# Kernel tuning notes

Measured on AMD Instinct MI355X. Metric: run time of the kernel, lower is better.

## Reference

```python
"""Bidirectional hybrid encoder trunk: DEPTH layers, each with parallel head groups
(bidirectional chunked gated DeltaNet | bidirectional Hawk RG-LRU) sharing one combined
input projection and one output projection, followed by a ConvGLU channel mixer and a
Gemma-3n style gated per-layer input embedding, then a final RMSNorm.
Inputs: x (BATCH, SEQ, D_MODEL), p (DEPTH, BATCH, SEQ, PLE_DIM), weights stacked over DEPTH.
Output: (BATCH, SEQ, D_MODEL).
"""
import math
import jax, jax.numpy as jnp
from jax import lax


D_MODEL = 1024
BATCH = 32
SEQ = 2048
DEPTH = 4

D_MIX = D_MODEL
DN_HEADS = 4
DN_HEAD_DIM = 128
DN_WIDTH = DN_HEADS * DN_HEAD_DIM
LRU_WIDTH = D_MIX - DN_WIDTH
LRU_BLOCKS = 8
LRU_BLOCK = LRU_WIDTH // LRU_BLOCKS
LRU_C = 8.0
SHORT_CONV = 4
SHORT_CONV_LEFT = 2
FFN_CONV = 3
FFN_CONV_LEFT = 1
D_FF = 2816
PLE_DIM = 256
CHUNK = 64
EPS = 1e-6

Q_OFF = 0
K_OFF = DN_WIDTH
V_OFF = 2 * DN_WIDTH
Z_OFF = 3 * DN_WIDTH
BETA_OFF = 4 * DN_WIDTH
ALPHA_OFF = BETA_OFF + 2 * DN_HEADS
LX_OFF = ALPHA_OFF + 2 * DN_HEADS
LG_OFF = LX_OFF + LRU_WIDTH
IN_COLS = LG_OFF + LRU_WIDTH


def rmsnorm(x, g):
    x32 = x.astype(jnp.float32)
    y = x32 * lax.rsqrt(jnp.mean(x32 * x32, axis=-1, keepdims=True) + EPS)
    return (y * g.astype(jnp.float32)).astype(x.dtype)


def l2norm(x):
    x32 = x.astype(jnp.float32)
    return (x32 * lax.rsqrt(jnp.sum(x32 * x32, axis=-1, keepdims=True) + EPS)).astype(x.dtype)


def dwconv(x, w, left):
    k = w.shape[0]
    s = x.shape[1]
    xp = jnp.pad(x, ((0, 0), (left, k - 1 - left), (0, 0)))
    out = xp[:, 0:s] * w[0]
    for j in range(1, k):
        out = out + xp[:, j:j + s] * w[j]
    return out


def flip(t):
    return jnp.flip(t, axis=1)


def gated_delta_chunked(q, k, v, g, beta):
    B, S, H, Dk = q.shape
    Dv = v.shape[-1]
    N = S // CHUNK
    f32 = jnp.float32

    def chunks(t):
        t = t.astype(f32).reshape((B, N, CHUNK) + t.shape[2:])
        return jnp.moveaxis(t, 3, 1)

    qc = chunks(q) * (Dk ** -0.5)
    kc, vc, gc, bc = chunks(k), chunks(v), chunks(g), chunks(beta)
    gcum = jnp.cumsum(gc, axis=-1)
    idx = jnp.arange(CHUNK)
    incl = idx[:, None] >= idx[None, :]
    strict = idx[:, None] > idx[None, :]
    decay = jnp.exp(jnp.where(incl, gcum[..., :, None] - gcum[..., None, :], -jnp.inf))
    kb = kc * bc[..., None]
    a_mat = jnp.where(strict, jnp.einsum('bhnid,bhnjd->bhnij', kb, kc) * decay, 0.0)
    rhs = jnp.concatenate([vc * bc[..., None], kb * jnp.exp(gcum)[..., None]], axis=-1)
    sol = lax.linalg.triangular_solve(a_mat, rhs, left_side=True, lower=True, unit_diagonal=True)
    u, w = sol[..., :Dv], sol[..., Dv:]
    attn = jnp.einsum('bhnid,bhnjd->bhnij', qc, kc) * decay
    glast = gcum[..., -1:]
    q_dec = qc * jnp.exp(gcum)[..., None]
    k_dec = kc * jnp.exp(glast - gcum)[..., None]
    cdec = jnp.exp(glast[..., 0])
    xs = tuple(jnp.moveaxis(t, 2, 0) for t in (q_dec, k_dec, w, u, attn, cdec))

    def step(state, inp):
        qd, kd, wi, ui, ai, cd = inp
        v_new = ui - jnp.einsum('bhcd,bhde->bhce', wi, state)
        o = jnp.einsum('bhcd,bhde->bhce', qd, state) + jnp.einsum('bhij,bhje->bhie', ai, v_new)
        state = state * cd[..., None, None] + jnp.einsum('bhcd,bhce->bhde', kd, v_new)
        return state, o

    state0 = jnp.zeros((B, H, Dk, Dv), f32)
    _, o = lax.scan(step, state0, xs)
    o = jnp.transpose(o, (1, 0, 3, 2, 4)).reshape(B, S, H, Dv)
    return o.astype(v.dtype)


def rglru(x, wa, ba, wx, bx, lam):
    B, S, W = x.shape
    xr = x.reshape(B, S, LRU_BLOCKS, LRU_BLOCK)
    r = jax.nn.sigmoid(jnp.einsum('bsnc,ncd->bsnd', xr, wa).reshape(B, S, W) + ba)
    ig = jax.nn.sigmoid(jnp.einsum('bsnc,ncd->bsnd', xr, wx).reshape(B, S, W) + bx)
    log_a = -LRU_C * r.astype(jnp.float32) * jax.nn.softplus(-lam.astype(jnp.float32))
    a = jnp.exp(log_a)
    b = jnp.sqrt(-jnp.expm1(2.0 * log_a)) * (ig * x).astype(jnp.float32)

    def combine(e1, e2):
        a1, b1 = e1
        a2, b2 = e2
        return a1 * a2, a2 * b1 + b2

    _, h = lax.associative_scan(combine, (a, b), axis=1)
    return h.astype(x.dtype)


def setup_inputs(seed: int = 0) -> dict:
    key = jax.random.key(seed)
    ks = iter(jax.random.split(key, 32))
    f32 = jnp.float32

    def nrm(shape, scale):
        return scale * jax.random.normal(next(ks), shape, f32)

    def gain(shape):
        return 1.0 + nrm(shape, 0.02)

    L, H = DEPTH, DN_HEADS
    x = nrm((BATCH, SEQ, D_MODEL), 1.0)
    p = nrm((DEPTH, BATCH, SEQ, PLE_DIM), 1.0)
    norm1_g = gain((L, D_MODEL))
    w_in = nrm((L, D_MODEL, IN_COLS), D_MODEL ** -0.5)
    dn_conv_w = nrm((L, SHORT_CONV, 3 * DN_WIDTH), SHORT_CONV ** -0.5)
    dn_a_log = jnp.log(jax.random.uniform(next(ks), (L, 2, H), f32, 1.0, 16.0))
    dt = jnp.exp(jax.random.uniform(next(ks), (L, 2, H), f32, math.log(1e-3), math.log(1e-1)))
    dn_dt_bias = dt + jnp.log(-jnp.expm1(-dt))
    dn_norm_g = gain((L, DN_HEAD_DIM))
    lru_conv_w = nrm((L, SHORT_CONV, LRU_WIDTH), SHORT_CONV ** -0.5)
    lru_conv_b = nrm((L, LRU_WIDTH), 0.02)
    lru_wa = nrm((L, 2, LRU_BLOCKS, LRU_BLOCK, LRU_BLOCK), LRU_BLOCK ** -0.5)
    lru_ba = nrm((L, 2, LRU_WIDTH), 0.02)
    lru_wx = nrm((L, 2, LRU_BLOCKS, LRU_BLOCK, LRU_BLOCK), LRU_BLOCK ** -0.5)
    lru_bx = nrm((L, 2, LRU_WIDTH), 0.02)
    a0 = jax.random.uniform(next(ks), (L, 2, LRU_WIDTH), f32, 0.9, 0.999) ** (1.0 / LRU_C)
    lru_lambda = jnp.log(a0) - jnp.log1p(-a0)
    lru_norm_g = gain((L, LRU_WIDTH))
    w_out = nrm((L, D_MIX, D_MODEL), D_MIX ** -0.5)
    norm2_g = gain((L, D_MODEL))
    ffn_wg = nrm((L, D_MODEL, D_FF), D_MODEL ** -0.5)
    ffn_wu = nrm((L, D_MODEL, D_FF), D_MODEL ** -0.5)
    ffn_conv_w = nrm((L, FFN_CONV, D_FF), FFN_CONV ** -0.5)
    ffn_conv_b = nrm((L, D_FF), 0.02)
    ffn_wd = nrm((L, D_FF, D_MODEL), D_FF ** -0.5)
    ple_norm_g = gain((L, D_MODEL))
    ple_wg = nrm((L, D_MODEL, D_MODEL), D_MODEL ** -0.5)
    ple_bg = nrm((L, D_MODEL), 0.02)
    ple_wp = nrm((L, PLE_DIM, D_MODEL), PLE_DIM ** -0.5)
    final_g = gain((D_MODEL,))
    return {'x': x, 'p': p, 'norm1_g': norm1_g, 'w_in': w_in, 'dn_conv_w': dn_conv_w,
            'dn_a_log': dn_a_log, 'dn_dt_bias': dn_dt_bias, 'dn_norm_g': dn_norm_g,
            'lru_conv_w': lru_conv_w, 'lru_conv_b': lru_conv_b, 'lru_wa': lru_wa, 'lru_ba': lru_ba,
            'lru_wx': lru_wx, 'lru_bx': lru_bx, 'lru_lambda': lru_lambda, 'lru_norm_g': lru_norm_g,
            'w_out': w_out, 'norm2_g': norm2_g, 'ffn_wg': ffn_wg, 'ffn_wu': ffn_wu,
            'ffn_conv_w': ffn_conv_w, 'ffn_conv_b': ffn_conv_b, 'ffn_wd': ffn_wd,
            'ple_norm_g': ple_norm_g, 'ple_wg': ple_wg, 'ple_bg': ple_bg, 'ple_wp': ple_wp,
            'final_g': final_g}


def reference(x, p, norm1_g, w_in, dn_conv_w, dn_a_log, dn_dt_bias, dn_norm_g,
              lru_conv_w, lru_conv_b, lru_wa, lru_ba, lru_wx, lru_bx, lru_lambda, lru_norm_g,
              w_out, norm2_g, ffn_wg, ffn_wu, ffn_conv_w, ffn_conv_b, ffn_wd,
              ple_norm_g, ple_wg, ple_bg, ple_wp, final_g):
    B, S, _ = x.shape
    H, Dh = DN_HEADS, DN_HEAD_DIM
    r = x
    for i in range(DEPTH):
        h = rmsnorm(r, norm1_g[i])
        proj = h @ w_in[i]
        qkv = jax.nn.silu(dwconv(proj[..., Q_OFF:Z_OFF], dn_conv_w[i], SHORT_CONV_LEFT))
        q = l2norm(qkv[..., Q_OFF:K_OFF].reshape(B, S, H, Dh))
        k = l2norm(qkv[..., K_OFF:V_OFF].reshape(B, S, H, Dh))
        v = qkv[..., V_OFF:Z_OFF].reshape(B, S, H, Dh)
        z = proj[..., Z_OFF:BETA_OFF].reshape(B, S, H, Dh)
        beta = jax.nn.sigmoid(proj[..., BETA_OFF:ALPHA_OFF].reshape(B, S, 2, H))
        alpha = proj[..., ALPHA_OFF:LX_OFF].reshape(B, S, 2, H).astype(jnp.float32)
        g = -jnp.exp(dn_a_log[i].astype(jnp.float32)) * jax.nn.softplus(alpha + dn_dt_bias[i].astype(jnp.float32))
        o_f = gated_delta_chunked(q, k, v, g[:, :, 0], beta[:, :, 0])
        o_b = flip(gated_delta_chunked(flip(q), flip(k), flip(v), flip(g[:, :, 1]), flip(beta[:, :, 1])))
        dn_out = (rmsnorm(o_f + o_b, dn_norm_g[i]) * jax.nn.silu(z)).reshape(B, S, DN_WIDTH)
        xc = dwconv(proj[..., LX_OFF:LG_OFF], lru_conv_w[i], SHORT_CONV_LEFT) + lru_conv_b[i]
        h_f = rglru(xc, lru_wa[i, 0], lru_ba[i, 0], lru_wx[i, 0], lru_bx[i, 0], lru_lambda[i, 0])
        h_b = flip(rglru(flip(xc), lru_wa[i, 1], lru_ba[i, 1], lru_wx[i, 1], lru_bx[i, 1], lru_lambda[i, 1]))
        lru_out = rmsnorm(jax.nn.gelu(proj[..., LG_OFF:IN_COLS]) * (h_f + h_b), lru_norm_g[i])
        r = r + jnp.concatenate([dn_out, lru_out], axis=-1) @ w_out[i]
        h2 = rmsnorm(r, norm2_g[i])
        gate = dwconv(h2 @ ffn_wg[i], ffn_conv_w[i], FFN_CONV_LEFT) + ffn_conv_b[i]
        r = r + (jax.nn.gelu(gate) * (h2 @ ffn_wu[i])) @ ffn_wd[i]
        pg = jax.nn.sigmoid(rmsnorm(r, ple_norm_g[i]) @ ple_wg[i] + ple_bg[i])
        r = r + pg * (p[i] @ ple_wp[i])
    return rmsnorm(r, final_g)
```

## Files before the change

kernel.hip:

```cpp
#include <hip/hip_runtime.h>
#include <hip/hip_cooperative_groups.h>
#include <cstdio>
#include <cstdint>
namespace cg = cooperative_groups;

#define LAS __attribute__((address_space(3)))
typedef unsigned short bf16_t;
typedef short bf16x8 __attribute__((ext_vector_type(8)));
typedef short s16x4 __attribute__((ext_vector_type(4)));
typedef float f32x2 __attribute__((ext_vector_type(2)));
typedef float f32x4 __attribute__((ext_vector_type(4)));
typedef float f32x16 __attribute__((ext_vector_type(16)));
typedef unsigned u32x4 __attribute__((ext_vector_type(4)));
typedef unsigned u32x2 __attribute__((ext_vector_type(2)));
typedef __bf16 bfx2_t __attribute__((ext_vector_type(2)));

constexpr int M_TOK = 65536, DM = 1024, SEQ = 2048, NB = 32, NL = 4;
constexpr int FF = 2816, PLE = 256, INC = 3088;
constexpr float EPS = 1e-6f;

constexpr size_t MiB = 1u << 20;
constexpr size_t WS_SS = 0;
constexpr size_t WS_WIN = 4 * MiB;
constexpr size_t WS_WOUT = WS_WIN + 26 * MiB;
// ... 358 lines not shown
__device__ __forceinline__ void prologue(PT pt, LAS unsigned char* lds, int gw, int NGW, int lane, int wave) {
    asm volatile("" : "+v"(lane));
    unsigned char* ws = pws(pt);
    { u32x4* z = (u32x4*)((u64*)(ws + WS_SSP) + M_TOK); const size_t n4 = (size_t)12 * M_TOK / 2;
      for (size_t i = (size_t)gw * 64 + lane; i < n4; i += (size_t)NGW * 64) z[i] = (u32x4){0u, 0u, 0u, 0u}; }
    for (int l = 0; l < NL; ++l) { u32x4* z = (u32x4*)((bf16_t*)(ws + WS_WIN) + ((size_t)l * 3328 + 2064) * 1024); const int n4 = 240 * 1024 / 8;
        for (int i = gw * 64 + lane; i < n4; i += NGW * 64) z[i] = (u32x4){0u, 0u, 0u, 0u}; }
    LAS float* scr = (LAS float*)(lds + wave * 16384);
    constexpr int I_IN = 16 * 97, I_OUT = 16 * 32, I_G = 16 * 88, I_D = 44 * 32, I_PG = 16 * 32, I_PP = 4 * 32, I_LA = 32;
    constexpr int PER_L = I_IN + I_OUT + 2 * I_G + I_D + I_PG + I_PP + 2 * I_LA;
    for (int it = gw; it < NL * PER_L; it += NGW) {
        const int l = it / PER_L; int r = it % PER_L;
        if (r < I_IN) { tr_item(pin(pt, I_WIN) + (size_t)l * DM * INC, DM, INC, (bf16_t*)(ws + WS_WIN) + (size_t)l * 3328 * 1024, 1024, pin(pt, I_N1G) + l * DM, RmIn(), scr, r, lane); continue; } r -= I_IN;
        if (r < I_OUT) { tr_item(pin(pt, I_WOUT) + (size_t)l * DM * DM, DM, DM, (bf16_t*)(ws + WS_WOUT) + (size_t)l * DM * DM, 1024, nullptr, RmId(), scr, r, lane); continue; } r -= I_OUT;
        if (r < I_G) { tr_item(pin(pt, I_FWG) + (size_t)l * DM * FF, DM, FF, (bf16_t*)(ws + WS_WG) + (size_t)l * FF * DM, 1024, pin(pt, I_N2G) + l * DM, RmId(), scr, r, lane); continue; } r -= I_G;
        if (r < I_G) { tr_item(pin(pt, I_FWU) + (size_t)l * DM * FF, DM, FF, (bf16_t*)(ws + WS_WU) + (size_t)l * FF * DM, 1024, pin(pt, I_N2G) + l * DM, RmId(), scr, r, lane); continue; } r -= I_G;
        if (r < I_D) { tr_item(pin(pt, I_FWD) + (size_t)l * FF * DM, FF, DM, (bf16_t*)(ws + WS_WD) + (size_t)l * DM * FF, FF, nullptr, RmId(), scr, r, lane); continue; } r -= I_D;
        if (r < I_PG) { tr_item(pin(pt, I_PWG) + (size_t)l * DM * DM, DM, DM, (bf16_t*)(ws + WS_WPG) + (size_t)l * DM * DM, 1024, pin(pt, I_PNG) + l * DM, RmId(), scr, r, lane); continue; } r -= I_PG;
        if (r < I_PP) { tr_item(pin(pt, I_PWP) + (size_t)l * PLE * DM, PLE, DM, (bf16_t*)(ws + WS_WP) + (size_t)l * DM * PLE, PLE, nullptr, RmId(), scr, r, lane); continue; } r -= I_PP;
        { const int gate = r / I_LA; r %= I_LA; const int mat = r >> 1, sub = r & 1;
          const float* src = pin(pt, gate ? I_LWX : I_LWA) + ((size_t)l * 16 + mat) * 4096;
          bf16_t* dst = (bf16_t*)(ws + WS_WAT) + (((size_t)l * 16 + mat) * 2 + gate) * 4096;
          tr_item(src, 64, 64, dst, 64, nullptr, RmId(), scr, sub, lane); }
    }
    const float* x = pin(pt, I_X); bf16_t* rb = (bf16_t*)(ws + WS_RB); u64* ss0 = (u64*)(ws + WS_SSP);
    for (int m = gw; m < M_TOK; m += NGW) { const f32x4* xr = (const f32x4*)(x + (size_t)m * DM) + lane; u32x2* o = (u32x2*)(rb + (size_t)m * DM) + lane; float s = 0.f;
#pragma unroll
        for (int j = 0; j < 4; ++j) { const f32x4 v = xr[64 * j]; s += (v[0] * v[0] + v[1] * v[1]) + (v[2] * v[2] + v[3] * v[3]); o[64 * j] = pk4(v); }
#pragma unroll
        for (int o2 = 1; o2 < 64; o2 <<= 1) s += __shfl_xor(s, o2);
        if (lane == 0) ss0[m] = ss_fix(s); }
}

__device__ __forceinline__ void lru_wave(PT pt, LAS unsigned char* wl, int wi, int layer, int lane) {
    asm volatile("" : "+v"(lane));
    unsigned char* ws = pws(pt);
    const int dq = wi & 3, n = (wi >> 2) & 7, dir = (wi >> 5) & 1, b = wi >> 6;
    const int fr = lane & 15, fq = lane >> 4;
    LAS unsigned char* XC = wl; LAS float* CW = (LAS float*)(wl + 2048);
#pragma unroll
    for (int tap = 0; tap < 4; ++tap) CW[tap * 64 + lane] = pin(pt, I_LCW)[((size_t)layer * 4 + tap) * 512 + 64 * n + lane];
    CW[256 + lane] = pin(pt, I_LCB)[(size_t)layer * 512 + 64 * n + lane];
    const bf16_t* wbase = (const bf16_t*)(ws + WS_WAT) + ((((size_t)layer * 2 + dir) * 8 + n) * 2) * 4096;
    bf16x8 Ba[2], Bx[2];
#pragma unroll
    for (int ks = 0; ks < 2; ++ks) { Ba[ks] = *(const bf16x8*)(wbase + (16 * dq + fr) * 64 + 32 * ks + 8 * fq); Bx[ks] = *(const bf16x8*)(wbase + 4096 + (16 * dq + fr) * 64 + 32 * ks + 8 * fq); }
    const int dch = 64 * n + 16 * dq + fr; const size_t pidx = ((size_t)layer * 2 + dir) * 512 + dch;
    const float ba = pin(pt, I_LBA)[pidx], bx = pin(pt, I_LBX)[pidx], sp8 = 8.0f * softplus_f(-pin(pt, I_LAM)[pidx]);
    const bf16_t* plx = (const bf16_t*)(ws + WS_PLX) + (size_t)b * SEQ * 512 + 64 * n;
    bf16_t* hout = (bf16_t*)(ws + (dir ? WS_HB : WS_HF)) + (size_t)b * SEQ * 512 + dch;
    const int ti = lane >> 2, cq = lane & 3;
    LDS_FENCE();
    float hprev = 0.f;
    for (int sc = 0; sc < 128; ++sc) {
        { const int tt = dir ? (SEQ - 1 - (16 * sc + ti)) : (16 * sc + ti);
          f32x4 xa[4];
#pragma unroll
          for (int q = 0; q < 4; ++q) xa[q] = *(const LAS f32x4*)(CW + 256 + 16 * cq + 4 * q);
#pragma unroll
          for (int tap = 0; tap < 4; ++tap) { const int t2 = tt + tap - 2;
              if (t2 >= 0 && t2 < SEQ) { const u32x4 x0 = *(const u32x4*)(plx + (size_t)t2 * 512 + 16 * cq), x1 = *(const u32x4*)(plx + (size_t)t2 * 512 + 16 * cq + 8);
                  const f32x4 w0 = *(const LAS f32x4*)(CW + tap * 64 + 16 * cq), w1 = *(const LAS f32x4*)(CW + tap * 64 + 16 * cq + 4), w2 = *(const LAS f32x4*)(CW + tap * 64 + 16 * cq + 8), w3 = *(const LAS f32x4*)(CW + tap * 64 + 16 * cq + 12);
                  xa[0][0] += w0[0] * bflo(x0.x); xa[0][1] += w0[1] * bfhi(x0.x); xa[0][2] += w0[2] * bflo(x0.y); xa[0][3] += w0[3] * bfhi(x0.y);
                  xa[1][0] += w1[0] * bflo(x0.z); xa[1][1] += w1[1] * bfhi(x0.z); xa[1][2] += w1[2] * bflo(x0.w); xa[1][3] += w1[3] * bfhi(x0.w);
                  xa[2][0] += w2[0] * bflo(x1.x); xa[2][1] += w2[1] * bfhi(x1.x); xa[2][2] += w2[2] * bflo(x1.y); xa[2][3] += w2[3] * bfhi(x1.y);
                  xa[3][0] += w3[0] * bflo(x1.z); xa[3][1] += w3[1] * bfhi(x1.z); xa[3][2] += w3[2] * bflo(x1.w); xa[3][3] += w3[3] * bfhi(x1.w); } }
          u32x4 o0, o1; o0.x = pk2(xa[0][0], xa[0][1]); o0.y = pk2(xa[0][2], xa[0][3]); o0.z = pk2(xa[1][0], xa[1][1]); o0.w = pk2(xa[1][2], xa[1][3]);
          o1.x = pk2(xa[2][0], xa[2][1]); o1.y = pk2(xa[2][2], xa[2][3]); o1.z = pk2(xa[3][0], xa[3][1]); o1.w = pk2(xa[3][2], xa[3][3]);
          *(LAS u32x4*)(XC + swz64(ti, 16 * cq)) = o0; *(LAS u32x4*)(XC + swz64(ti, 16 * cq + 8)) = o1; }
        LDS_FENCE();
        const bf16x8 A0 = *(const LAS bf16x8*)(XC + swz64(fr, 8 * fq)), A1 = *(const LAS bf16x8*)(XC + swz64(fr, 32 + 8 * fq));
        f32x4 ca = {0.f, 0.f, 0.f, 0.f}, cx = {0.f, 0.f, 0.f, 0.f};
        ca = MFMA16(A0, Ba[0], ca); ca = MFMA16(A1, Ba[1], ca); cx = MFMA16(A0, Bx[0], cx); cx = MFMA16(A1, Bx[1], cx);
        float Ac[4], Hc[4];
#pragma unroll
        for (int jj = 0; jj < 4; ++jj) { const float xv = bf2f(*(const LAS unsigned short*)(XC + swz64(4 * fq + jj, 16 * dq + fr)));
            const float r = sigm(ca[jj] + ba), ig = sigm(cx[jj] + bx), a = fexp(-r * sp8);
            const float bt = sqrtf(fmaxf(1.0f - a * a, 0.f)) * ig * xv;
            Hc[jj] = jj ? (a * Hc[jj - 1] + bt) : bt; Ac[jj] = jj ? (a * Ac[jj - 1]) : a; }
        LDS_FENCE();
        float A = Ac[3], Bv = Hc[3];
        { const float A1s = __shfl_up(A, 16), B1s = __shfl_up(Bv, 16); if (fq >= 1) { Bv = A * B1s + Bv; A = A * A1s; } }
        { const float A2s = __shfl_up(A, 32), B2s = __shfl_up(Bv, 32); if (fq >= 2) { Bv = A * B2s + Bv; A = A * A2s; } }
        float Ae = __shfl_up(A, 16), Be = __shfl_up(Bv, 16); if (fq == 0) { Ae = 1.f; Be = 0.f; }
        const float hin = Ae * hprev + Be;
        float hv[4];
#pragma unroll
        for (int jj = 0; jj < 4; ++jj) hv[jj] = Ac[jj] * hin + Hc[jj];
        hprev = __shfl(hv[3], 48 + fr);
#pragma unroll
        for (int jj = 0; jj < 4; ++jj) { const int i = 4 * fq + jj; const int t2 = dir ? (SEQ - 1 - (16 * sc + i)) : (16 * sc + i);
            hout[(size_t)t2 * 512] = (bf16_t)(pk2(hv[jj], 0.f) & 0xffffu); }
    }
}

constexpr int DP_BUF0 = 0, DP_BUF1 = 49152, DP_KL = 49152, DP_QL = 49152 + 16384, DP_VL = 49152 + 32768, DP_VEC = 98304;
__device__ __forceinline__ void dp_item(PT pt, LAS unsigned char* lds, int item, int layer, int tid, int lane, int w) {
    asm volatile("" : "+v"(tid)); lane = tid & 63; asm volatile("" : "+s"(w));
    unsigned char* ws = pws(pt);
    const int b = item >> 7, h = (item >> 5) & 3, n = item & 31;
    const size_t rowbase = (size_t)b * SEQ + 64 * n;
    LAS float* VEC = (LAS float*)(lds + DP_VEC);
    __syncthreads();
    { const int i = tid >> 3, c = tid & 7; const int t = 64 * n + i; const size_t R = rowbase + i;
      const bf16_t* pq = (const bf16_t*)(ws + WS_PQKV);
#pragma unroll 1
      for (int mat = 0; mat < 3; ++mat) { const int colb = mat * 512 + h * 128 + 16 * c;
          f32x4 a[4] = {{0.f, 0.f, 0.f, 0.f}, {0.f, 0.f, 0.f, 0.f}, {0.f, 0.f, 0.f, 0.f}, {0.f, 0.f, 0.f, 0.f}};
#pragma unroll
          for (int tap = 0; tap < 4; ++tap) { const int t2 = t + tap - 2;
              if (t2 >= 0 && t2 < SEQ) { const bf16_t* xp = pq + (R + tap - 2) * 1536 + colb; const u32x4 x0 = *(const u32x4*)xp, x1 = *(const u32x4*)(xp + 8);
                  const float* wp = pin(pt, I_DNCW) + ((size_t)layer * 4 + tap) * 1536 + colb; const f32x4 w0 = *(const f32x4*)wp, w1 = *(const f32x4*)(wp + 4), w2 = *(const f32x4*)(wp + 8), w3 = *(const f32x4*)(wp + 12);
                  a[0][0] += w0[0] * bflo(x0.x); a[0][1] += w0[1] * bfhi(x0.x); a[0][2] += w0[2] * bflo(x0.y); a[0][3] += w0[3] * bfhi(x0.y);
                  a[1][0] += w1[0] * bflo(x0.z); a[1][1] += w1[1] * bfhi(x0.z); a[1][2] += w1[2] * bflo(x0.w); a[1][3] += w1[3] * bfhi(x0.w);
                  a[2][0] += w2[0] * bflo(x1.x); a[2][1] += w2[1] * bfhi(x1.x); a[2][2] += w2[2] * bflo(x1.y); a[2][3] += w2[3] * bfhi(x1.y);
                  a[3][0] += w3[0] * bflo(x1.z); a[3][1] += w3[1] * bfhi(x1.z); a[3][2] += w3[2] * bflo(x1.w); a[3][3] += w3[3] * bfhi(x1.w); } }
          float ssq = 0.f;
#pragma unroll
          for (int q = 0; q < 4; ++q)
#pragma unroll
              for (int e = 0; e < 4; ++e) { const float v = a[q][e]; const float s = v * sigm(v); a[q][e] = s; ssq += s * s; }
          float scale = 1.f;
          if (mat < 2) { ssq += __shfl_xor(ssq, 1); ssq += __shfl_xor(ssq, 2); ssq += __shfl_xor(ssq, 4); scale = rsqrtf(ssq + EPS); if (mat == 0) scale *= 0.08838834764831845f; }
          u32x4 o0, o1; o0.x = pk2(a[0][0] * scale, a[0][1] * scale); o0.y = pk2(a[0][2] * scale, a[0][3] * scale); o0.z = pk2(a[1][0] * scale, a[1][1] * scale); o0.w = pk2(a[1][2] * scale, a[1][3] * scale);
          o1.x = pk2(a[2][0] * scale, a[2][1] * scale); o1.y = pk2(a[2][2] * scale, a[2][3] * scale); o1.z = pk2(a[3][0] * scale, a[3][1] * scale); o1.w = pk2(a[3][2] * scale, a[3][3] * scale);
          const int lbase = (mat == 0) ? DP_QL : (mat == 1 ? DP_KL : DP_VL);
          *(LAS u32x4*)(lds + lbase + swz128(i, 16 * c)) = o0; *(LAS u32x4*)(lds + lbase + swz128(i, 16 * c + 8)) = o1;
          if (mat < 2) { bf16_t* gp = (bf16_t*)(ws + (mat == 0 ? WS_QH : WS_KH)) + R * 512 + h * 128 + 16 * c; *(u32x4*)gp = o0; *(u32x4*)(gp + 8) = o1; } }
    }
    if (w == 0) {
        const float* gp = (const float*)(ws + WS_GATES) + (rowbase + lane) * 16;
        const float bF = sigm(gp[h]), bB = sigm(gp[4 + h]);
        float gF = -expf(pin(pt, I_ALOG)[layer * 8 + h]) * softplus_f(gp[8 + h] + pin(pt, I_DTB)[layer * 8 + h]);
        float gB = -expf(pin(pt, I_ALOG)[layer * 8 + 4 + h]) * softplus_f(gp[12 + h] + pin(pt, I_DTB)[layer * 8 + 4 + h]);
#pragma unroll
        for (int off = 1; off < 64; off <<= 1) { const float v = __shfl_up(gF, off); if (lane >= off) gF += v; const float u = __shfl_down(gB, off); if (lane + off < 64) gB += u; }
        const float glF = __shfl(gF, 63), glB = __shfl(gB, 0);
        VEC[lane] = bF; VEC[64 + lane] = gF; VEC[128 + lane] = bB; VEC[192 + lane] = gB;
        float* v0 = (float*)(ws + WS_VEC) + (size_t)item * 256; float* v1 = v0 + (size_t)4096 * 256;
        v0[lane] = bF; v0[64 + lane] = fexp(gF); v0[128 + lane] = fexp(glF - gF); if (lane == 0) v0[192] = fexp(glF);
        v1[lane] = bB; v1[64 + lane] = fexp(gB); v1[128 + lane] = fexp(glB - gB); if (lane == 0) v1[192] = fexp(glB);
    }
    __syncthreads();
    { const int e = tid >> 2, jq = tid & 3; unsigned vv[8];
#pragma unroll
      for (int p = 0; p < 8; ++p) { const unsigned lo = *(const LAS unsigned short*)(lds + DP_VL + swz128(16 * jq + 2 * p, e)), hi = *(const LAS unsigned short*)(lds + DP_VL + swz128(16 * jq + 2 * p + 1, e)); vv[p] = lo | (hi << 16); }
      bf16_t* gp = (bf16_t*)(ws + WS_VT) + (size_t)item * 8192 + e * 64 + 16 * jq;
      *(u32x4*)gp = (u32x4){vv[0], vv[1], vv[2], vv[3]}; *(u32x4*)(gp + 8) = (u32x4){vv[4], vv[5], vv[6], vv[7]}; }
    const int r32 = lane & 31, hi = lane >> 5;
    { const int kind = w >> 2, q = w & 3, ta = q >> 1, tb = q & 1;
      f32x16 acc; for (int r = 0; r < 16; ++r) acc[r] = 0.f;
      const int bbase = kind ? DP_QL : DP_KL;
#pragma unroll
      for (int ks = 0; ks < 8; ++ks) { const bf16x8 av = *(const LAS bf16x8*)(lds + DP_KL + swz128(32 * ta + r32, 16 * ks + 8 * hi)), bv = *(const LAS bf16x8*)(lds + bbase + swz128(32 * tb + r32, 16 * ks + 8 * hi)); acc = MFMA32(av, bv, acc); }
      const int gb = 32 * tb + r32;
#pragma unroll
      for (int dir = 0; dir < 2; ++dir) { const LAS float* bet = VEC + dir * 128; const LAS float* gc = VEC + dir * 128 + 64;
          const float gcl = gc[gb], betl = bet[gb];
#pragma unroll
          for (int g = 0; g < 4; ++g) { const int ga0 = 32 * ta + 8 * g + 4 * hi; const f32x4 gca = *(const LAS f32x4*)(gc + ga0), bea = *(const LAS f32x4*)(bet + ga0);
              if (kind == 0) { f32x4 xv, yv, pv;
#pragma unroll
                  for (int jj = 0; jj < 4; ++jj) { const int ga = ga0 + jj; const float kk = acc[4 * g + jj];
                      const bool mx = dir ? (gb < ga) : (gb > ga), my = dir ? (ga < gb) : (ga > gb);
                      xv[jj] = mx ? (-betl * kk * fexp(gcl - gca[jj])) : 0.f; yv[jj] = my ? (-bea[jj] * kk * fexp(gca[jj] - gcl)) : 0.f; pv[jj] = (ga == gb) ? 1.f : 0.f; }
                  LAS unsigned char* bb = lds + DP_BUF0 + dir * 24576 + swz64(gb, ga0);
                  *(LAS u32x2*)bb = pk4(xv); *(LAS u32x2*)(bb + 8192) = pk4(yv); *(LAS u32x2*)(bb + 16384) = pk4(pv);
              } else { f32x4 av4;
#pragma unroll
                  for (int jj = 0; jj < 4; ++jj) { const int ga = ga0 + jj; const bool ma = dir ? (gb <= ga) : (gb >= ga); av4[jj] = ma ? (acc[4 * g + jj] * fexp(gcl - gca[jj])) : 0.f; }
                  *(u32x2*)((bf16_t*)(ws + WS_AT) + ((size_t)dir * 4096 + item) * 4096 + gb * 64 + ga0) = pk4(av4); } } }
    }
    __syncthreads();
    { const int dir = w >> 2, q = w & 3, ti = q >> 1, tj = q & 1;
      f32x16 pacc; for (int r = 0; r < 16; ++r) pacc[r] = (32 * tj + crow(r, hi) == 32 * ti + r32) ? 1.f : 0.f;
#pragma unroll 1
      for (int rd = 0; rd < 6; ++rd) { LAS unsigned char* cur = lds + ((rd & 1) ? DP_BUF1 : DP_BUF0) + dir * 24576; LAS unsigned char* nxt = lds + ((rd & 1) ? DP_BUF0 : DP_BUF1) + dir * 24576;
          bf16x8 xf[4], yf[4], pf[4];
#pragma unroll
          for (int ks = 0; ks < 4; ++ks) { xf[ks] = *(const LAS bf16x8*)(cur + swz64(32 * ti + r32, 16 * ks + 8 * hi)); yf[ks] = *(const LAS bf16x8*)(cur + 8192 + swz64(32 * tj + r32, 16 * ks + 8 * hi)); pf[ks] = *(const LAS bf16x8*)(cur + 16384 + swz64(32 * ti + r32, 16 * ks + 8 * hi)); }
#pragma unroll
          for (int ks = 0; ks < 4; ++ks) pacc = MFMA32(yf[ks], pf[ks], pacc);
          if (rd < 5) { f32x16 xa, ya; for (int r = 0; r < 16; ++r) { xa[r] = 0.f; ya[r] = 0.f; }
#pragma unroll
              for (int ks = 0; ks < 4; ++ks) { xa = MFMA32(yf[ks], xf[ks], xa); ya = MFMA32(xf[ks], yf[ks], ya); }
#pragma unroll
              for (int g = 0; g < 4; ++g) { const int c0 = 8 * g + 4 * hi;
                  *(LAS u32x2*)(nxt + swz64(32 * ti + r32, 32 * tj + c0)) = pk4((f32x4){xa[4 * g], xa[4 * g + 1], xa[4 * g + 2], xa[4 * g + 3]});
                  *(LAS u32x2*)(nxt + 8192 + swz64(32 * tj + r32, 32 * ti + c0)) = pk4((f32x4){ya[4 * g], ya[4 * g + 1], ya[4 * g + 2], ya[4 * g + 3]});
                  *(LAS u32x2*)(nxt + 16384 + swz64(32 * ti + r32, 32 * tj + c0)) = pk4((f32x4){pacc[4 * g], pacc[4 * g + 1], pacc[4 * g + 2], pacc[4 * g + 3]}); }
              __syncthreads(); } }
      bf16_t* tg = (bf16_t*)(ws + WS_TM) + ((size_t)dir * 4096 + item) * 4096 + (32 * ti + r32) * 64 + 32 * tj + 4 * hi;
#pragma unroll
      for (int g = 0; g < 4; ++g) *(u32x2*)(tg + 8 * g) = pk4((f32x4){pacc[4 * g], pacc[4 * g + 1], pacc[4 * g + 2], pacc[4 * g + 3]});
    }
}

constexpr int DR_K = 0, DR_Q = 16384, DR_KT = 32768, DR_VT = 49152, DR_T = 65536, DR_A = 73728, DR_VEC = 81920, DR_PRIV = 83968;
__device__ __forceinline__ void dr_item(PT pt, LAS unsigned char* lds, int item, int tid, int lane, int w) {
    asm volatile("" : "+v"(tid)); lane = tid & 63; asm volatile("" : "+s"(w));
    unsigned char* ws = pws(pt);
    const int dir = item & 1, h = (item >> 1) & 3, b = item >> 3;
    const int fr = lane & 15, fq = lane >> 4, es = 16 * w;
// ... 200 lines not shown
#define SS_(k) ((u64*)(pws(pt) + WS_SSP) + (size_t)(k) * M_TOK)
__global__ void __launch_bounds__(512, 2) fwd_kernel(Params P) {
    extern __shared__ __attribute__((aligned(16))) unsigned char lds_raw[];
    LAS unsigned char* lds = (LAS unsigned char*)lds_raw;
    cg::grid_group grid = cg::this_grid();
    const int tid = threadIdx.x, lane = tid & 63, wave = __builtin_amdgcn_readfirstlane(tid >> 6);
    const int G = gridDim.x, bx = blockIdx.x; const int gw = bx * 8 + wave, NGW = G * 8;
    PT pt = (PT)(lds + LDS_BYTES - 256);
    volatile LAS unsigned* xst = (volatile LAS unsigned*)(lds + LDS_BYTES - 512);
    if (tid == 0) { xst[0] = 0u; xst[1] = 0u;
#pragma unroll
        for (int i = 0; i < 28; ++i) { const unsigned long long v = (unsigned long long)P.in[i]; pt[2 * i] = (unsigned)v; pt[2 * i + 1] = (unsigned)(v >> 32); }
        { const unsigned long long v = (unsigned long long)P.out; pt[56] = (unsigned)v; pt[57] = (unsigned)(v >> 32); }
        { const unsigned long long v = (unsigned long long)P.ws; pt[58] = (unsigned)v; pt[59] = (unsigned)(v >> 32); }
    }
    __syncthreads();
    (void)xcd_barrier_post((unsigned*)P.ws, xst);

    PH(0) prologue(pt, lds, gw, NGW, lane, wave);
    __syncthreads();
    grid.sync();

#pragma unroll 1
    for (int layer = 0; layer < NL; ++layer) {
        PH(1) { pg8::Gemm g{layer == 0 ? RB_ : RBN_, (const bf16_t*)(pws(pt) + WS_WIN) + (size_t)layer * 3328 * 1024, M_TOK, 2304, 1024}; pg8::StaticOrder S; S.init(M_TOK, 2304, G, bx);
          EpiStore E{SS_(3 * layer), (bf16_t*)(pws(pt) + WS_PQKV), 1536, (bf16_t*)(pws(pt) + WS_PLX), 512, 6, (float*)(pws(pt) + WS_GATES), 8};
          pg8::gemm_phase<EpiStore, pg8::StaticOrder, true, true>(lds, g, S, E);
          int tl = tid; asm volatile("" : "+v"(tl));
          const f32x4* ps = (const f32x4*)(pin(pt, I_P) + (size_t)layer * M_TOK * PLE); u32x2* pd = (u32x2*)(pws(pt) + WS_PB);
          for (size_t i = (size_t)bx * 512 + tl; i < (size_t)M_TOK * PLE / 4; i += (size_t)G * 512) pd[i] = pk4(ps[i]);
          if (layer > 0) { const u32x4* cs = (const u32x4*)RBN_; u32x4* cd = (u32x4*)RB_;
              for (size_t i = (size_t)bx * 512 + tl; i < (size_t)M_TOK * DM / 8; i += (size_t)G * 512) cd[i] = cs[i]; } }
        GRID_BAR();
        PH(2) for (int wi = gw; wi < 2048; wi += NGW) lru_wave(pt, lds + wave * 16384, wi, layer, lane);
        PH(3) for (int it = bx; it < 4096; it += G) dp_item(pt, lds, it, layer, tid, lane, wave);
        GRID_BAR();
        PH(4) for (int it = bx; it < 256; it += G) dr_item(pt, lds, it, tid, lane, wave);
        __syncthreads();
        PH(5) { pg8::Gemm g{RB_, (const bf16_t*)(pws(pt) + WS_WIN) + ((size_t)layer * 3328 + 2304) * 1024, M_TOK, 1024, 1024}; pg8::StaticOrder S; S.init(M_TOK, 1024, G, bx);
          EpiStore E{SS_(3 * layer), (bf16_t*)(pws(pt) + WS_PZ), 512, (bf16_t*)(pws(pt) + WS_PLG), 512, 2, nullptr, 99};
          pg8::gemm_phase<EpiStore, pg8::StaticOrder, true, true>(lds, g, S, E); }
        GRID_BAR();
        PH(6) m2_rows(pt, layer, gw, NGW, lane);
        GRID_BAR();
        PH(7) { pg8::Gemm g{(const bf16_t*)(pws(pt) + WS_AMIX), (const bf16_t*)(pws(pt) + WS_WOUT) + (size_t)layer * DM * DM, M_TOK, 1024, 1024}; pg8::StaticOrder S; S.init(M_TOK, 1024, G, bx);
          EpiResid<0> E{layer == 0 ? pin(pt, I_X) : pout(pt), pout(pt), RB_, SS_(3 * layer + 1), nullptr, nullptr, nullptr};
          pg8::gemm_phase<EpiResid<0>, pg8::StaticOrder, true, true>(lds, g, S, E); }
        GRID_BAR();
        PH(8) { pg8::Gemm g{RB_, (const bf16_t*)(pws(pt) + WS_WG) + (size_t)layer * FF * DM, M_TOK, FF, 1024}; pg8::StaticOrder S; S.init(M_TOK, FF, G, bx);
          EpiStore E{SS_(3 * layer + 1), (bf16_t*)(pws(pt) + WS_G), FF, nullptr, 0, 99, nullptr, 99};
          pg8::gemm_phase<EpiStore, pg8::StaticOrder, true, true>(lds, g, S, E); }
        GRID_BAR();
        PH(9) { pg8::Gemm g{RB_, (const bf16_t*)(pws(pt) + WS_WU) + (size_t)layer * FF * DM, M_TOK, FF, 1024}; pg8::StaticOrder S; S.init(M_TOK, FF, G, bx);
          EpiGlu E{SS_(3 * layer + 1), (const bf16_t*)(pws(pt) + WS_G), pin(pt, I_FCW) + (size_t)layer * 3 * FF, pin(pt, I_FCB) + (size_t)layer * FF, (bf16_t*)(pws(pt) + WS_ACT)};
          pg8::gemm_phase<EpiGlu, pg8::StaticOrder, true, true>(lds, g, S, E); }
        GRID_BAR();
        PH(10) { pg8::Gemm g{(const bf16_t*)(pws(pt) + WS_ACT), (const bf16_t*)(pws(pt) + WS_WD) + (size_t)layer * DM * FF, M_TOK, 1024, FF}; pg8::StaticOrder S; S.init(M_TOK, 1024, G, bx);
          EpiResid<0> E{pout(pt), pout(pt), RB_, SS_(3 * layer + 2), nullptr, nullptr, nullptr};
          pg8::gemm_phase<EpiResid<0>, pg8::StaticOrder, true, true>(lds, g, S, E); }
        __syncthreads();
        PH(11) { pg8::Gemm g{(const bf16_t*)(pws(pt) + WS_PB), (const bf16_t*)(pws(pt) + WS_WP) + (size_t)layer * DM * PLE, M_TOK, 1024, PLE}; pg8::StaticOrder S; S.init(M_TOK, 1024, G, bx);
          EpiStore E{nullptr, (bf16_t*)(pws(pt) + WS_PP), 1024, nullptr, 0, 99, nullptr, 99};
          pg8::gemm_phase<EpiStore, pg8::StaticOrder, true, true>(lds, g, S, E); }
        GRID_BAR();
        PH(12) { pg8::Gemm g{RB_, (const bf16_t*)(pws(pt) + WS_WPG) + (size_t)layer * DM * DM, M_TOK, 1024, 1024}; pg8::StaticOrder S; S.init(M_TOK, 1024, G, bx);
          EpiResid<1> E{pout(pt), pout(pt), RBN_, SS_(3 * layer + 3), SS_(3 * layer + 2), pin(pt, I_PBG) + (size_t)layer * DM, (const bf16_t*)(pws(pt) + WS_PP)};
          pg8::gemm_phase<EpiResid<1>, pg8::StaticOrder, true, true>(lds, g, S, E); }
        GRID_BAR();
// ... 28 lines not shown
```

Measured before the change: 13.81 ms.

## Restructure RG-LRU scan per block with prefetch and cache DN conv weights in LDS

The LRU scan moves from one wave per work item to 8-wave blocks. Each lane now computes 4 conv channels from weights held in registers, and the next chunk's inputs are prefetched while the current one is processed. Results go through double-buffered LDS guarded by block barriers, and exp/sqrt use hardware intrinsics. In the DeltaNet prep, all conv taps are loaded up front, conv weights are staged once per block in LDS, and gate loads are issued early. The decay exponent is rewritten as exp(-|d|). The LDS weight staging assumes every item a block handles shares the same head index, which depends on the grid size. The added per-step __syncthreads in the scan may also cost latency.

Result: faster. 13.13 ms (-4.9%).

```diff
diff --git a/kernel.hip b/kernel.hip
--- a/kernel.hip
+++ b/kernel.hip
@@ -414,53 +414,52 @@
         if (lane == 0) ss0[m] = ss_fix(s); }
 }
 
-__device__ __forceinline__ void lru_wave(PT pt, LAS unsigned char* wl, int wi, int layer, int lane) {
-    asm volatile("" : "+v"(lane));
+__device__ __forceinline__ void lru_block(PT pt, LAS unsigned char* lds, int bi, int layer, int tid) {
+    asm volatile("" : "+v"(tid));
+    const int lane = tid & 63, w = tid >> 6;
     unsigned char* ws = pws(pt);
+    const int wi = bi * 8 + w;
     const int dq = wi & 3, n = (wi >> 2) & 7, dir = (wi >> 5) & 1, b = wi >> 6;
     const int fr = lane & 15, fq = lane >> 4;
-    LAS unsigned char* XC = wl; LAS float* CW = (LAS float*)(wl + 2048);
-#pragma unroll
-    for (int tap = 0; tap < 4; ++tap) CW[tap * 64 + lane] = pin(pt, I_LCW)[((size_t)layer * 4 + tap) * 512 + 64 * n + lane];
-    CW[256 + lane] = pin(pt, I_LCB)[(size_t)layer * 512 + 64 * n + lane];
+    LAS unsigned char* XCB = lds + (w >> 2) * 4096;
+    const int ti = lane >> 2, cq = lane & 3;
+    const int cch = 64 * n + 16 * dq + 4 * cq;
+    f32x4 cw4[4];
+#pragma unroll
+    for (int tap = 0; tap < 4; ++tap) cw4[tap] = *(const f32x4*)(pin(pt, I_LCW) + ((size_t)layer * 4 + tap) * 512 + cch);
+    const f32x4 cb4 = *(const f32x4*)(pin(pt, I_LCB) + (size_t)layer * 512 + cch);
     const bf16_t* wbase = (const bf16_t*)(ws + WS_WAT) + ((((size_t)layer * 2 + dir) * 8 + n) * 2) * 4096;
     bf16x8 Ba[2], Bx[2];
 #pragma unroll
     for (int ks = 0; ks < 2; ++ks) { Ba[ks] = *(const bf16x8*)(wbase + (16 * dq + fr) * 64 + 32 * ks + 8 * fq); Bx[ks] = *(const bf16x8*)(wbase + 4096 + (16 * dq + fr) * 64 + 32 * ks + 8 * fq); }
     const int dch = 64 * n + 16 * dq + fr; const size_t pidx = ((size_t)layer * 2 + dir) * 512 + dch;
-    const float ba = pin(pt, I_LBA)[pidx], bx = pin(pt, I_LBX)[pidx], sp8 = 8.0f * softplus_f(-pin(pt, I_LAM)[pidx]);
-    const bf16_t* plx = (const bf16_t*)(ws + WS_PLX) + (size_t)b * SEQ * 512 + 64 * n;
+    const float ba = pin(pt, I_LBA)[pidx], bx = pin(pt, I_LBX)[pidx], sp8 = 8.0f * 1.4426950408889634f * softplus_f(-pin(pt, I_LAM)[pidx]);
+    const bf16_t* plx = (const bf16_t*)(ws + WS_PLX) + (size_t)b * SEQ * 512 + cch;
     bf16_t* hout = (bf16_t*)(ws + (dir ? WS_HB : WS_HF)) + (size_t)b * SEQ * 512 + dch;
-    const int ti = lane >> 2, cq = lane & 3;
-    LDS_FENCE();
+    u32x2 xr[4];
+#define LRU_LOAD(scn) do { const int tt_ = dir ? (SEQ - 1 - (16 * (scn) + ti)) : (16 * (scn) + ti); _Pragma("unroll") for (int tap = 0; tap < 4; ++tap) { const int t2_ = tt_ + tap - 2; \
+        xr[tap] = (u32x2){0u, 0u}; if (t2_ >= 0 && t2_ < SEQ) xr[tap] = *(const u32x2*)(plx + (size_t)t2_ * 512); } } while (0)
+    LRU_LOAD(0);
     float hprev = 0.f;
+    __syncthreads();
+#pragma unroll 1
     for (int sc = 0; sc < 128; ++sc) {
-        { const int tt = dir ? (SEQ - 1 - (16 * sc + ti)) : (16 * sc + ti);
-          f32x4 xa[4];
-#pragma unroll
-          for (int q = 0; q < 4; ++q) xa[q] = *(const LAS f32x4*)(CW + 256 + 16 * cq + 4 * q);
-#pragma unroll
-          for (int tap = 0; tap < 4; ++tap) { const int t2 = tt + tap - 2;
-              if (t2 >= 0 && t2 < SEQ) { const u32x4 x0 = *(const u32x4*)(plx + (size_t)t2 * 512 + 16 * cq), x1 = *(const u32x4*)(plx + (size_t)t2 * 512 + 16 * cq + 8);
-                  const f32x4 w0 = *(const LAS f32x4*)(CW + tap * 64 + 16 * cq), w1 = *(const LAS f32x4*)(CW + tap * 64 + 16 * cq + 4), w2 = *(const LAS f32x4*)(CW + tap * 64 + 16 * cq + 8), w3 = *(const LAS f32x4*)(CW + tap * 64 + 16 * cq + 12);
-                  xa[0][0] += w0[0] * bflo(x0.x); xa[0][1] += w0[1] * bfhi(x0.x); xa[0][2] += w0[2] * bflo(x0.y); xa[0][3] += w0[3] * bfhi(x0.y);
-                  xa[1][0] += w1[0] * bflo(x0.z); xa[1][1] += w1[1] * bfhi(x0.z); xa[1][2] += w1[2] * bflo(x0.w); xa[1][3] += w1[3] * bfhi(x0.w);
-                  xa[2][0] += w2[0] * bflo(x1.x); xa[2][1] += w2[1] * bfhi(x1.x); xa[2][2] += w2[2] * bflo(x1.y); xa[2][3] += w2[3] * bfhi(x1.y);
-                  xa[3][0] += w3[0] * bflo(x1.z); xa[3][1] += w3[1] * bfhi(x1.z); xa[3][2] += w3[2] * bflo(x1.w); xa[3][3] += w3[3] * bfhi(x1.w); } }
-          u32x4 o0, o1; o0.x = pk2(xa[0][0], xa[0][1]); o0.y = pk2(xa[0][2], xa[0][3]); o0.z = pk2(xa[1][0], xa[1][1]); o0.w = pk2(xa[1][2], xa[1][3]);
-          o1.x = pk2(xa[2][0], xa[2][1]); o1.y = pk2(xa[2][2], xa[2][3]); o1.z = pk2(xa[3][0], xa[3][1]); o1.w = pk2(xa[3][2], xa[3][3]);
-          *(LAS u32x4*)(XC + swz64(ti, 16 * cq)) = o0; *(LAS u32x4*)(XC + swz64(ti, 16 * cq + 8)) = o1; }
-        LDS_FENCE();
+        LAS unsigned char* XC = XCB + (sc & 1) * 2048;
+        { f32x4 xa = cb4;
+#pragma unroll
+          for (int tap = 0; tap < 4; ++tap) { xa[0] += cw4[tap][0] * bflo(xr[tap].x); xa[1] += cw4[tap][1] * bfhi(xr[tap].x); xa[2] += cw4[tap][2] * bflo(xr[tap].y); xa[3] += cw4[tap][3] * bfhi(xr[tap].y); }
+          *(LAS u32x2*)(XC + swz64(ti, 16 * dq + 4 * cq)) = pk4(xa); }
+        if (sc + 1 < 128) LRU_LOAD(sc + 1);
+        __syncthreads();
         const bf16x8 A0 = *(const LAS bf16x8*)(XC + swz64(fr, 8 * fq)), A1 = *(const LAS bf16x8*)(XC + swz64(fr, 32 + 8 * fq));
         f32x4 ca = {0.f, 0.f, 0.f, 0.f}, cx = {0.f, 0.f, 0.f, 0.f};
         ca = MFMA16(A0, Ba[0], ca); ca = MFMA16(A1, Ba[1], ca); cx = MFMA16(A0, Bx[0], cx); cx = MFMA16(A1, Bx[1], cx);
         float Ac[4], Hc[4];
 #pragma unroll
         for (int jj = 0; jj < 4; ++jj) { const float xv = bf2f(*(const LAS unsigned short*)(XC + swz64(4 * fq + jj, 16 * dq + fr)));
-            const float r = sigm(ca[jj] + ba), ig = sigm(cx[jj] + bx), a = fexp(-r * sp8);
-            const float bt = sqrtf(fmaxf(1.0f - a * a, 0.f)) * ig * xv;
+            const float r = sigm(ca[jj] + ba), ig = sigm(cx[jj] + bx), a = __builtin_amdgcn_exp2f(-r * sp8);
+            const float bt = __builtin_amdgcn_sqrtf(fmaxf(1.0f - a * a, 0.f)) * ig * xv;
             Hc[jj] = jj ? (a * Hc[jj - 1] + bt) : bt; Ac[jj] = jj ? (a * Ac[jj - 1]) : a; }
-        LDS_FENCE();
         float A = Ac[3], Bv = Hc[3];
         { const float A1s = __shfl_up(A, 16), B1s = __shfl_up(Bv, 16); if (fq >= 1) { Bv = A * B1s + Bv; A = A * A1s; } }
         { const float A2s = __shfl_up(A, 32), B2s = __shfl_up(Bv, 32); if (fq >= 2) { Bv = A * B2s + Bv; A = A * A2s; } }
@@ -474,9 +473,10 @@
         for (int jj = 0; jj < 4; ++jj) { const int i = 4 * fq + jj; const int t2 = dir ? (SEQ - 1 - (16 * sc + i)) : (16 * sc + i);
             hout[(size_t)t2 * 512] = (bf16_t)(pk2(hv[jj], 0.f) & 0xffffu); }
     }
-}
-
-constexpr int DP_BUF0 = 0, DP_BUF1 = 49152, DP_KL = 49152, DP_QL = 49152 + 16384, DP_VL = 49152 + 32768, DP_VEC = 98304;
+#undef LRU_LOAD
+}
+
+constexpr int DP_BUF0 = 0, DP_BUF1 = 49152, DP_KL = 49152, DP_QL = 49152 + 16384, DP_VL = 49152 + 32768, DP_VEC = 98304, DP_CWL = 99328;
 __device__ __forceinline__ void dp_item(PT pt, LAS unsigned char* lds, int item, int layer, int tid, int lane, int w) {
     asm volatile("" : "+v"(tid)); lane = tid & 63; asm volatile("" : "+s"(w));
     unsigned char* ws = pws(pt);
@@ -484,24 +484,31 @@
     const size_t rowbase = (size_t)b * SEQ + 64 * n;
     LAS float* VEC = (LAS float*)(lds + DP_VEC);
     __syncthreads();
+    f32x4 gpre = {0.f, 0.f, 0.f, 0.f};
+    if (w == 0) { const float* gp = (const float*)(ws + WS_GATES) + (rowbase + lane) * 16 + h; gpre[0] = gp[0]; gpre[1] = gp[4]; gpre[2] = gp[8]; gpre[3] = gp[12]; }
     { const int i = tid >> 3, c = tid & 7; const int t = 64 * n + i; const size_t R = rowbase + i;
       const bf16_t* pq = (const bf16_t*)(ws + WS_PQKV);
-#pragma unroll 1
-      for (int mat = 0; mat < 3; ++mat) { const int colb = mat * 512 + h * 128 + 16 * c;
+      u32x4 xin[3][4][2];
+#pragma unroll
+      for (int mat = 0; mat < 3; ++mat)
+#pragma unroll
+          for (int tap = 0; tap < 4; ++tap) { const int t2 = t + tap - 2; xin[mat][tap][0] = (u32x4){0u, 0u, 0u, 0u}; xin[mat][tap][1] = (u32x4){0u, 0u, 0u, 0u};
+              if (t2 >= 0 && t2 < SEQ) { const bf16_t* xp = pq + (R + tap - 2) * 1536 + mat * 512 + h * 128 + 16 * c; xin[mat][tap][0] = *(const u32x4*)xp; xin[mat][tap][1] = *(const u32x4*)(xp + 8); } }
+#pragma unroll
+      for (int mat = 0; mat < 3; ++mat) {
           f32x4 a[4] = {{0.f, 0.f, 0.f, 0.f}, {0.f, 0.f, 0.f, 0.f}, {0.f, 0.f, 0.f, 0.f}, {0.f, 0.f, 0.f, 0.f}};
 #pragma unroll
-          for (int tap = 0; tap < 4; ++tap) { const int t2 = t + tap - 2;
-              if (t2 >= 0 && t2 < SEQ) { const bf16_t* xp = pq + (R + tap - 2) * 1536 + colb; const u32x4 x0 = *(const u32x4*)xp, x1 = *(const u32x4*)(xp + 8);
-                  const float* wp = pin(pt, I_DNCW) + ((size_t)layer * 4 + tap) * 1536 + colb; const f32x4 w0 = *(const f32x4*)wp, w1 = *(const f32x4*)(wp + 4), w2 = *(const f32x4*)(wp + 8), w3 = *(const f32x4*)(wp + 12);
-                  a[0][0] += w0[0] * bflo(x0.x); a[0][1] += w0[1] * bfhi(x0.x); a[0][2] += w0[2] * bflo(x0.y); a[0][3] += w0[3] * bfhi(x0.y);
-                  a[1][0] += w1[0] * bflo(x0.z); a[1][1] += w1[1] * bfhi(x0.z); a[1][2] += w1[2] * bflo(x0.w); a[1][3] += w1[3] * bfhi(x0.w);
-                  a[2][0] += w2[0] * bflo(x1.x); a[2][1] += w2[1] * bfhi(x1.x); a[2][2] += w2[2] * bflo(x1.y); a[2][3] += w2[3] * bfhi(x1.y);
-                  a[3][0] += w3[0] * bflo(x1.z); a[3][1] += w3[1] * bfhi(x1.z); a[3][2] += w3[2] * bflo(x1.w); a[3][3] += w3[3] * bfhi(x1.w); } }
+          for (int tap = 0; tap < 4; ++tap) { const u32x4 x0 = xin[mat][tap][0], x1 = xin[mat][tap][1];
+              const LAS float* wp = (const LAS float*)(lds + DP_CWL) + (mat * 4 + tap) * 128 + 16 * c; const f32x4 w0 = *(const LAS f32x4*)wp, w1 = *(const LAS f32x4*)(wp + 4), w2 = *(const LAS f32x4*)(wp + 8), w3 = *(const LAS f32x4*)(wp + 12);
+              a[0][0] += w0[0] * bflo(x0.x); a[0][1] += w0[1] * bfhi(x0.x); a[0][2] += w0[2] * bflo(x0.y); a[0][3] += w0[3] * bfhi(x0.y);
+              a[1][0] += w1[0] * bflo(x0.z); a[1][1] += w1[1] * bfhi(x0.z); a[1][2] += w1[2] * bflo(x0.w); a[1][3] += w1[3] * bfhi(x0.w);
+              a[2][0] += w2[0] * bflo(x1.x); a[2][1] += w2[1] * bfhi(x1.x); a[2][2] += w2[2] * bflo(x1.y); a[2][3] += w2[3] * bfhi(x1.y);
+              a[3][0] += w3[0] * bflo(x1.z); a[3][1] += w3[1] * bfhi(x1.z); a[3][2] += w3[2] * bflo(x1.w); a[3][3] += w3[3] * bfhi(x1.w); }
           float ssq = 0.f;
 #pragma unroll
           for (int q = 0; q < 4; ++q)
 #pragma unroll
-              for (int e = 0; e < 4; ++e) { const float v = a[q][e]; const float s = v * sigm(v); a[q][e] = s; ssq += s * s; }
+              for (int e = 0; e < 4; ++e) { const float v = a[q][e]; const float sv = v * sigm(v); a[q][e] = sv; ssq += sv * sv; }
           float scale = 1.f;
           if (mat < 2) { ssq += __shfl_xor(ssq, 1); ssq += __shfl_xor(ssq, 2); ssq += __shfl_xor(ssq, 4); scale = rsqrtf(ssq + EPS); if (mat == 0) scale *= 0.08838834764831845f; }
           u32x4 o0, o1; o0.x = pk2(a[0][0] * scale, a[0][1] * scale); o0.y = pk2(a[0][2] * scale, a[0][3] * scale); o0.z = pk2(a[1][0] * scale, a[1][1] * scale); o0.w = pk2(a[1][2] * scale, a[1][3] * scale);
@@ -511,10 +518,9 @@
           if (mat < 2) { bf16_t* gp = (bf16_t*)(ws + (mat == 0 ? WS_QH : WS_KH)) + R * 512 + h * 128 + 16 * c; *(u32x4*)gp = o0; *(u32x4*)(gp + 8) = o1; } }
     }
     if (w == 0) {
-        const float* gp = (const float*)(ws + WS_GATES) + (rowbase + lane) * 16;
-        const float bF = sigm(gp[h]), bB = sigm(gp[4 + h]);
-        float gF = -expf(pin(pt, I_ALOG)[layer * 8 + h]) * softplus_f(gp[8 + h] + pin(pt, I_DTB)[layer * 8 + h]);
-        float gB = -expf(pin(pt, I_ALOG)[layer * 8 + 4 + h]) * softplus_f(gp[12 + h] + pin(pt, I_DTB)[layer * 8 + 4 + h]);
+        const float bF = sigm(gpre[0]), bB = sigm(gpre[1]);
+        float gF = -expf(pin(pt, I_ALOG)[layer * 8 + h]) * softplus_f(gpre[2] + pin(pt, I_DTB)[layer * 8 + h]);
+        float gB = -expf(pin(pt, I_ALOG)[layer * 8 + 4 + h]) * softplus_f(gpre[3] + pin(pt, I_DTB)[layer * 8 + 4 + h]);
 #pragma unroll
         for (int off = 1; off < 64; off <<= 1) { const float v = __shfl_up(gF, off); if (lane >= off) gF += v; const float u = __shfl_down(gB, off); if (lane + off < 64) gB += u; }
         const float glF = __shfl(gF, 63), glB = __shfl(gB, 0);
@@ -545,12 +551,13 @@
 #pragma unroll
                   for (int jj = 0; jj < 4; ++jj) { const int ga = ga0 + jj; const float kk = acc[4 * g + jj];
                       const bool mx = dir ? (gb < ga) : (gb > ga), my = dir ? (ga < gb) : (ga > gb);
-                      xv[jj] = mx ? (-betl * kk * fexp(gcl - gca[jj])) : 0.f; yv[jj] = my ? (-bea[jj] * kk * fexp(gca[jj] - gcl)) : 0.f; pv[jj] = (ga == gb) ? 1.f : 0.f; }
+                      const float ed = kk * fexp(-fabsf(gcl - gca[jj]));
+                      xv[jj] = mx ? (-betl * ed) : 0.f; yv[jj] = my ? (-bea[jj] * ed) : 0.f; pv[jj] = (ga == gb) ? 1.f : 0.f; }
                   LAS unsigned char* bb = lds + DP_BUF0 + dir * 24576 + swz64(gb, ga0);
                   *(LAS u32x2*)bb = pk4(xv); *(LAS u32x2*)(bb + 8192) = pk4(yv); *(LAS u32x2*)(bb + 16384) = pk4(pv);
               } else { f32x4 av4;
 #pragma unroll
-                  for (int jj = 0; jj < 4; ++jj) { const int ga = ga0 + jj; const bool ma = dir ? (gb <= ga) : (gb >= ga); av4[jj] = ma ? (acc[4 * g + jj] * fexp(gcl - gca[jj])) : 0.f; }
+                  for (int jj = 0; jj < 4; ++jj) { const int ga = ga0 + jj; const bool ma = dir ? (gb <= ga) : (gb >= ga); av4[jj] = ma ? (acc[4 * g + jj] * fexp(-fabsf(gcl - gca[jj]))) : 0.f; }
                   *(u32x2*)((bf16_t*)(ws + WS_AT) + ((size_t)dir * 4096 + item) * 4096 + gb * 64 + ga0) = pk4(av4); } } }
     }
     __syncthreads();
@@ -817,8 +824,11 @@
           if (layer > 0) { const u32x4* cs = (const u32x4*)RBN_; u32x4* cd = (u32x4*)RB_;
               for (size_t i = (size_t)bx * 512 + tl; i < (size_t)M_TOK * DM / 8; i += (size_t)G * 512) cd[i] = cs[i]; } }
         GRID_BAR();
-        PH(2) for (int wi = gw; wi < 2048; wi += NGW) lru_wave(pt, lds + wave * 16384, wi, layer, lane);
-        PH(3) for (int it = bx; it < 4096; it += G) dp_item(pt, lds, it, layer, tid, lane, wave);
+        PH(2) for (int bi = bx; bi < 256; bi += G) lru_block(pt, lds, bi, layer, tid);
+        PH(3) { __syncthreads();
+          { int tl = tid; asm volatile("" : "+v"(tl)); const int hh = (bx >> 5) & 3; const float* cwg = pin(pt, I_DNCW) + (size_t)layer * 4 * 1536;
+            for (int e = tl; e < 1536; e += 512) { const int mat = e >> 9, tap = (e >> 7) & 3, ch = e & 127; ((LAS float*)(lds + DP_CWL))[e] = cwg[tap * 1536 + mat * 512 + hh * 128 + ch]; } }
+          for (int it = bx; it < 4096; it += G) dp_item(pt, lds, it, layer, tid, lane, wave); }
         GRID_BAR();
         PH(4) for (int it = bx; it < 256; it += G) dr_item(pt, lds, it, tid, lane, wave);
         __syncthreads();
```
